# Performance work log

Hardware: AMD Instinct MI355X
Metric: run time of the kernel (lower is better)

## Reference

```python
import jax, jax.numpy as jnp
from jax import lax

D_MODEL = 1024
BATCH = 4
SEQ = 8192
DEPTH = 2

RW_HEADS = 8
RW_HEAD_DIM = 64
RW_WIDTH = RW_HEADS * RW_HEAD_DIM
RW_DECAY_RANK = 64
RW_ICLR_RANK = 64
RW_GATE_RANK = 128
RW_COLS = 3 * RW_WIDTH + RW_DECAY_RANK + RW_ICLR_RANK + RW_GATE_RANK
RW_GN_EPS = 64e-5
RET_HEADS = 4
RET_QK_DIM = 64
RET_V_DIM = 128
RET_QK_WIDTH = RET_HEADS * RET_QK_DIM
RET_V_WIDTH = RET_HEADS * RET_V_DIM
RET_COLS = 2 * RET_QK_WIDTH + 2 * RET_V_WIDTH
RET_CHUNK = 128
ROPE_BASE = 10000.0
SG_GROUPS = 4
SG_CHUNK = 128
SG_WIDTH = 512
SG_GROUP_DIM = SG_WIDTH // SG_GROUPS
SG_COLS = 2 * SG_WIDTH
N_BRANCH = 3
BRANCH_WIDTH = 512
GATE_COLS = N_BRANCH * D_MODEL
IN_COLS = RW_COLS + RET_COLS + SG_COLS + GATE_COLS
D_FF = 2816
CONV_WIDTH = 3
EPS = 1e-6


def rmsnorm(x, g):
    xf = x.astype(jnp.float32)
    y = xf * lax.rsqrt(jnp.mean(xf * xf, axis=-1, keepdims=True) + EPS) * g.astype(jnp.float32)
    return y.astype(x.dtype)


def rwkv7_scan(r, w, k, v, kk, a):
    B, S, H, N = r.shape

    def step(state, inp):
        r_t, w_t, k_t, v_t, kk_t, a_t = inp
        sa = jnp.einsum('bhvk,bhk->bhv', state, -kk_t)
        state = (state * w_t[:, :, None, :]
                 + sa[..., None] * (kk_t * a_t)[:, :, None, :]
                 + v_t[..., None] * k_t[:, :, None, :])
        y = jnp.einsum('bhvk,bhk->bhv', state, r_t)
        return state, y

    xs = tuple(jnp.moveaxis(t.astype(jnp.float32), 1, 0) for t in (r, w, k, v, kk, a))
    s0 = jnp.zeros((B, H, N, N), jnp.float32)
    _, ys = lax.scan(step, s0, xs)
    return jnp.moveaxis(ys, 0, 1)


def rwkv7_branch(p, mu, w0, w_up, a0, a_up, g_up, k_k, k_a, r_k, lnx_g, lnx_b):
    B, S, _ = p.shape
    p_prev = jnp.pad(p, ((0, 0), (1, 0), (0, 0)))[:, :S]
    p = p + mu * (p_prev - p)
    cuts = [RW_WIDTH, 2 * RW_WIDTH, 3 * RW_WIDTH, 3 * RW_WIDTH + RW_DECAY_RANK,
            3 * RW_WIDTH + RW_DECAY_RANK + RW_ICLR_RANK]
    r, k, v, wd, ad, gd = jnp.split(p, cuts, axis=-1)
    w = -jax.nn.softplus(-(w0 + jnp.tanh(wd) @ w_up)) - 0.5
    decay = jnp.exp(-jnp.exp(w.astype(jnp.float32)))
    a = jax.nn.sigmoid(a0 + ad @ a_up)
    g = jax.nn.sigmoid(gd) @ g_up
    kk = (k * k_k).astype(jnp.float32)
    k = k * (1.0 + (a - 1.0) * k_a)

    def heads(t):
        return t.reshape(B, S, RW_HEADS, RW_HEAD_DIM)

    r, k, v, decay, a, kk = map(heads, (r, k, v, decay, a, kk))
    kk = kk / jnp.maximum(jnp.sqrt(jnp.sum(kk * kk, axis=-1, keepdims=True)), 1e-12)
    y = rwkv7_scan(r, decay, k, v, kk, a)
    mean = jnp.mean(y, axis=-1, keepdims=True)
    var = jnp.mean(jnp.square(y - mean), axis=-1, keepdims=True)
    y = (y - mean) * lax.rsqrt(var + RW_GN_EPS) * lnx_g + lnx_b
    y = y + jnp.sum(r * k * r_k, axis=-1, keepdims=True) * v
    return (y.reshape(B, S, RW_WIDTH) * g).astype(p.dtype)


def rotary(t, cos, sin):
    t1, t2 = jnp.split(t, 2, axis=-1)
    c = cos[None, :, None, :]
    s = sin[None, :, None, :]
    return jnp.concatenate([t1 * c - t2 * s, t2 * c + t1 * s], axis=-1)


def retention_branch(p, cos, sin):
    B, S, _ = p.shape
    nC = S // RET_CHUNK
    q, k, v, g = jnp.split(p, [RET_QK_WIDTH, 2 * RET_QK_WIDTH, 2 * RET_QK_WIDTH + RET_V_WIDTH], axis=-1)
    q = rotary(q.reshape(B, S, RET_HEADS, RET_QK_DIM), cos, sin)
    k = rotary(k.reshape(B, S, RET_HEADS, RET_QK_DIM), cos, sin) * (RET_QK_DIM ** -0.5)
    v = v.reshape(B, S, RET_HEADS, RET_V_DIM)

    def chunks(t):
        return t.reshape(B, nC, RET_CHUNK, RET_HEADS, t.shape[-1]).transpose(0, 3, 1, 2, 4)

    qc, kc, vc = chunks(q), chunks(k), chunks(v)
    log_gamma = jnp.log(1.0 - 2.0 ** (-5.0 - jnp.arange(RET_HEADS, dtype=jnp.float32)))
    pos = jnp.arange(RET_CHUNK, dtype=jnp.float32)
    diff = pos[:, None] - pos[None, :]
    decay_in = jnp.where(diff[None] >= 0,
                         jnp.exp(jnp.maximum(diff, 0.0)[None] * log_gamma[:, None, None]), 0.0)
    scores = jnp.einsum('bhnid,bhnjd->bhnij', qc, kc) * decay_in[:, None]
    inner = jnp.einsum('bhnij,bhnje->bhnie', scores, vc)
    k_dec = jnp.exp((RET_CHUNK - 1.0 - pos)[None] * log_gamma[:, None])
    kv = jnp.einsum('bhnjd,bhnje,hj->nbhde', kc, vc, k_dec).astype(jnp.float32)
    chunk_decay = jnp.exp(RET_CHUNK * log_gamma)[None, :, None, None]

    def step(R, kv_n):
        return R * chunk_decay + kv_n, R

    _, R_prev = lax.scan(step, jnp.zeros((B, RET_HEADS, RET_QK_DIM, RET_V_DIM), jnp.float32), kv)
    q_dec = jnp.exp((pos + 1.0)[None] * log_gamma[:, None])
    cross = jnp.einsum('bhnid,nbhde,hi->bhnie', qc, R_prev, q_dec)
    y = (inner + cross).transpose(0, 2, 3, 1, 4).reshape(B, S, RET_HEADS, RET_V_DIM)
    y = y * lax.rsqrt(jnp.mean(y * y, axis=-1, keepdims=True) + EPS)
    return (y.reshape(B, S, RET_V_WIDTH) * jax.nn.silu(g)).astype(p.dtype)


def sgu_branch(p, ln_g, ln_b, w_s, b_s):
    B, S, _ = p.shape
    nC = S // SG_CHUNK
    z = jax.nn.gelu(p, approximate=False)
    u, v = jnp.split(z, 2, axis=-1)
    vf = v.astype(jnp.float32)
    mean = jnp.mean(vf, axis=-1, keepdims=True)
    var = jnp.mean(jnp.square(vf - mean), axis=-1, keepdims=True)
    v = ((vf - mean) * lax.rsqrt(var + EPS) * ln_g + ln_b).astype(p.dtype)
    vc = v.reshape(B, nC, SG_CHUNK, SG_GROUPS, SG_GROUP_DIM)
    causal = jnp.tril(jnp.ones((SG_CHUNK, SG_CHUNK), dtype=bool))
    w = jnp.where(causal[None], w_s, 0.0)
    mixed = jnp.einsum('gij,bnjgd->bnigd', w, vc) + b_s.T[:, :, None]
    return u * mixed.reshape(B, S, SG_WIDTH)


def conv_ffn(h, w_up, conv_w, conv_b, w_down):
    S = h.shape[1]
    u = h @ w_up
    up = jnp.pad(u, ((0, 0), (CONV_WIDTH - 1, 0), (0, 0)))
    c = conv_b
    for j in range(CONV_WIDTH):
        c = c + conv_w[j] * up[:, j:j + S]
    gate, val = jnp.split(c, 2, axis=-1)
    return (jax.nn.silu(gate) * val) @ w_down


def _normal(k, shape, scale):
    return scale * jax.random.normal(k, shape, jnp.float32)


def setup_inputs(seed: int = 0) -> dict:
    key = jax.random.key(seed)
    ks = jax.random.split(key, 32)
    L = DEPTH
    f32 = jnp.float32
    return {
        "x": jax.random.normal(ks[0], (BATCH, SEQ, D_MODEL), f32),
        "norm1_g": 1.0 + _normal(ks[1], (L, D_MODEL), 0.05),
        "w_in": _normal(ks[2], (L, D_MODEL, IN_COLS), D_MODEL ** -0.5),
        "rw_mu": jax.random.uniform(ks[3], (L, RW_COLS), f32),
        "rw_w0": jax.random.uniform(ks[4], (L, RW_WIDTH), f32, -6.0, 1.0),
        "rw_w_up": _normal(ks[5], (L, RW_DECAY_RANK, RW_WIDTH), 0.1 * RW_DECAY_RANK ** -0.5),
        "rw_a0": _normal(ks[6], (L, RW_WIDTH), 0.1),
        "rw_a_up": _normal(ks[7], (L, RW_ICLR_RANK, RW_WIDTH), 0.3 * RW_ICLR_RANK ** -0.5),
        "rw_g_up": _normal(ks[8], (L, RW_GATE_RANK, RW_WIDTH), RW_GATE_RANK ** -0.5),
        "rw_k_k": 0.85 + _normal(ks[9], (L, RW_WIDTH), 0.05),
        "rw_k_a": 1.0 + _normal(ks[10], (L, RW_WIDTH), 0.05),
        "rw_r_k": _normal(ks[11], (L, RW_HEADS, RW_HEAD_DIM), 0.1),
        "rw_lnx_g": 1.0 + _normal(ks[12], (L, RW_HEADS, RW_HEAD_DIM), 0.05),
        "rw_lnx_b": _normal(ks[13], (L, RW_HEADS, RW_HEAD_DIM), 0.02),
        "sg_ln_g": 1.0 + _normal(ks[14], (L, SG_WIDTH), 0.05),
        "sg_ln_b": _normal(ks[15], (L, SG_WIDTH), 0.02),
        "sg_w_s": _normal(ks[16], (L, SG_GROUPS, SG_CHUNK, SG_CHUNK), SG_CHUNK ** -0.5),
        "sg_b": 1.0 + _normal(ks[17], (L, SG_GROUPS, SG_CHUNK), 0.1),
        "w_branch": _normal(ks[18], (L, N_BRANCH, BRANCH_WIDTH, D_MODEL), BRANCH_WIDTH ** -0.5),
        "w_out": _normal(ks[19], (L, D_MODEL, D_MODEL), 0.5 * D_MODEL ** -0.5),
        "norm2_g": 1.0 + _normal(ks[20], (L, D_MODEL), 0.05),
        "ffn_w_up": _normal(ks[21], (L, D_MODEL, 2 * D_FF), D_MODEL ** -0.5),
        "ffn_conv_w": _normal(ks[22], (L, CONV_WIDTH, 2 * D_FF), CONV_WIDTH ** -0.5),
        "ffn_conv_b": _normal(ks[23], (L, 2 * D_FF), 0.02),
        "ffn_w_down": _normal(ks[24], (L, D_FF, D_MODEL), 0.5 * D_FF ** -0.5),
        "final_g": 1.0 + _normal(ks[25], (D_MODEL,), 0.05),
    }


def reference(x, norm1_g, w_in, rw_mu, rw_w0, rw_w_up, rw_a0, rw_a_up, rw_g_up, rw_k_k, rw_k_a,
              rw_r_k, rw_lnx_g, rw_lnx_b, sg_ln_g, sg_ln_b, sg_w_s, sg_b, w_branch, w_out,
              norm2_g, ffn_w_up, ffn_conv_w, ffn_conv_b, ffn_w_down, final_g):
    B, S, _ = x.shape
    inv_freq = 1.0 / (ROPE_BASE ** jnp.linspace(0.0, 1.0, RET_QK_DIM // 2, dtype=jnp.float32))
    ang = jnp.arange(S, dtype=jnp.float32)[:, None] * inv_freq[None, :]
    cos, sin = jnp.cos(ang), jnp.sin(ang)
    in_cuts = [RW_COLS, RW_COLS + RET_COLS, RW_COLS + RET_COLS + SG_COLS]
    for l in range(DEPTH):
        h = rmsnorm(x, norm1_g[l])
        p = h @ w_in[l]
        p_rw, p_ret, p_sg, gate_logits = jnp.split(p, in_cuts, axis=-1)
        y_rw = rwkv7_branch(p_rw, rw_mu[l], rw_w0[l], rw_w_up[l], rw_a0[l], rw_a_up[l], rw_g_up[l],
                            rw_k_k[l], rw_k_a[l], rw_r_k[l], rw_lnx_g[l], rw_lnx_b[l])
        y_ret = retention_branch(p_ret, cos, sin)
        y_sg = sgu_branch(p_sg, sg_ln_g[l], sg_ln_b[l], sg_w_s[l], sg_b[l])
        branches = jnp.stack([y_rw, y_ret, y_sg], axis=2)
        proj = jnp.einsum('bsgc,gcd->bsgd', branches, w_branch[l])
        gates = jax.nn.sigmoid(gate_logits.reshape(B, S, N_BRANCH, D_MODEL))
        x = x + jnp.sum(gates * proj, axis=2) @ w_out[l]
        x = x + conv_ffn(rmsnorm(x, norm2_g[l]), ffn_w_up[l], ffn_conv_w[l], ffn_conv_b[l], ffn_w_down[l])
    return rmsnorm(x, final_g)
```

## Files before the change

kernel.hip:

```cpp
#include <hip/hip_runtime.h>
#include <hip/hip_cooperative_groups.h>
#include <cstdio>
#include <cstdint>
namespace cg = cooperative_groups;

#ifndef COOP
#define COOP 1
#endif

#define DEV __device__ __forceinline__
typedef unsigned short u16;
typedef short bf16x8 __attribute__((ext_vector_type(8)));
typedef float f32x16 __attribute__((ext_vector_type(16)));

#define NTHR 512
#define NTOK 32768
#define SEQ 8192
#define DM 1024
#define INC 7424
#define DFF 2816
#define MiB (1048576ull)

#define OFF_ROPE (64ull * 1024)
#define OFF_RSTD (OFF_ROPE + 2 * MiB)
// ... 108 lines not shown
    *(u32x4*)(An + st_off + 192 * 72) = S.a3;
  }
  *(u32x4*)(Bn + st_off) = S.b0;
  *(u32x4*)(Bn + st_off + 64 * 72) = S.b1;
}
template <int MT>
DEV void g_compute(f32x16 (&acc)[MT][2], const u16* Ab, const u16* Bb) {
#pragma unroll
  for (int ks = 0; ks < 4; ++ks) {
    bf16x8 a[MT], b[2];
#pragma unroll
    for (int i = 0; i < MT; ++i) a[i] = *(const bf16x8*)(Ab + i * 32 * 72 + ks * 16);
#pragma unroll
    for (int j = 0; j < 2; ++j) b[j] = *(const bf16x8*)(Bb + j * 32 * 72 + ks * 16);
#pragma unroll
    for (int i = 0; i < MT; ++i)
#pragma unroll
      for (int j = 0; j < 2; ++j) acc[i][j] = __builtin_amdgcn_mfma_f32_32x32x16_bf16(a[i], b[j], acc[i][j], 0, 0, 0);
  }
}
template <int MT>
DEV void gemm_tile(f32x16 (&acc)[MT][2], const u16* A, long lda, int arow0, int azero_below, int arow_max,
                   const u16* B, long ldb, int K, u16* smem) {
  constexpr int TM = 128 * MT;
  constexpr int ASZ = TM * 72, BSZ = 128 * 72;
  constexpr int NA = TM / 64;
  const int tid = my_tid(), lane = tid & 63, wave = tid >> 6, wm = wave >> 1, wn = wave & 1;
  const int crow = tid >> 3, ckc = tid & 7;
  GStage<NA> s0, s1;
  const u16* Ak = A + ckc * 8;
  const int arow = arow0 + crow;
  const u16* bp0 = B + (long)crow * ldb + ckc * 8;
  const u16* bp1 = B + (long)(crow + 64) * ldb + ckc * 8;
  const int nk = K >> 6;
  const int arow_l = (wm * 32 * MT + (lane & 31)) * 72 + (lane >> 5) * 8;
  const int brow_l = (wn * 64 + (lane & 31)) * 72 + (lane >> 5) * 8;
  const int st_off = crow * 72 + ckc * 8;
  g_load<NA>(s0, Ak, lda, arow, azero_below, arow_max, bp0, bp1, 0);
  g_store<NA>(s0, smem, smem + ASZ, st_off);
  g_load<NA>(s1, Ak, lda, arow, azero_below, arow_max, bp0, bp1, 64);
  __syncthreads();
  for (int kt = 0; kt < nk; kt += 2) {
    if (kt + 2 < nk) g_load<NA>(s0, Ak, lda, arow, azero_below, arow_max, bp0, bp1, (kt + 2) * 64);
    g_compute<MT>(acc, smem + arow_l, smem + ASZ + brow_l);
    g_store<NA>(s1, smem + (ASZ + BSZ), smem + (ASZ + BSZ) + ASZ, st_off);
    __syncthreads();
    if (kt + 3 < nk) g_load<NA>(s1, Ak, lda, arow, azero_below, arow_max, bp0, bp1, (kt + 3) * 64);
    g_compute<MT>(acc, smem + (ASZ + BSZ) + arow_l, smem + (ASZ + BSZ) + ASZ + brow_l);
    if (kt + 2 < nk) g_store<NA>(s0, smem, smem + ASZ, st_off);
    __syncthreads();
  }
}
struct GStageB { u32x4 a0, a1, a2, a3, b0, b1, b2, b3; };
DEV void gb_load(GStageB& S, const u16* A, long lda, int arow, int azero_below, int arow_max, const u16* Bk, long ldb, int ko) {
  S.a0 = g_ld_a(A, lda, arow, azero_below, arow_max, ko);
  S.a1 = g_ld_a(A, lda, arow + 64, azero_below, arow_max, ko);
  S.a2 = g_ld_a(A, lda, arow + 128, azero_below, arow_max, ko);
  S.a3 = g_ld_a(A, lda, arow + 192, azero_below, arow_max, ko);
  S.b0 = *(const u32x4*)(Bk + ko);
  S.b1 = *(const u32x4*)(Bk + 64 * ldb + ko);
  S.b2 = *(const u32x4*)(Bk + 128 * ldb + ko);
  S.b3 = *(const u32x4*)(Bk + 192 * ldb + ko);
}
DEV void gb_store(const GStageB& S, u16* An, u16* Bn, int st_off) {
  *(u32x4*)(An + st_off) = S.a0;
  *(u32x4*)(An + st_off + 64 * 72) = S.a1;
  *(u32x4*)(An + st_off + 128 * 72) = S.a2;
  *(u32x4*)(An + st_off + 192 * 72) = S.a3;
  *(u32x4*)(Bn + st_off) = S.b0;
  *(u32x4*)(Bn + st_off + 64 * 72) = S.b1;
  *(u32x4*)(Bn + st_off + 128 * 72) = S.b2;
  *(u32x4*)(Bn + st_off + 192 * 72) = S.b3;
}
DEV void gb_compute(f32x16 (&acc)[2][4], const u16* Ab, const u16* Bb) {
#pragma unroll
  for (int ks = 0; ks < 4; ++ks) {
    bf16x8 a[2], b[4];
#pragma unroll
    for (int i = 0; i < 2; ++i) a[i] = *(const bf16x8*)(Ab + i * 32 * 72 + ks * 16);
#pragma unroll
    for (int j = 0; j < 4; ++j) b[j] = *(const bf16x8*)(Bb + j * 32 * 72 + ks * 16);
#pragma unroll
    for (int i = 0; i < 2; ++i)
#pragma unroll
      for (int j = 0; j < 4; ++j) acc[i][j] = __builtin_amdgcn_mfma_f32_32x32x16_bf16(a[i], b[j], acc[i][j], 0, 0, 0);
  }
}
DEV void gemm_big(f32x16 (&acc)[2][4], const u16* A, long lda, int arow0, int azero_below, int arow_max,
                  const u16* B, long ldb, int K, u16* smem) {
  constexpr int ASZ = 256 * 72, BSZ = 256 * 72;
  const int tid = my_tid(), lane = tid & 63, wave = tid >> 6, wm = wave >> 1, wn = wave & 1;
  const int crow = tid >> 3, ckc = tid & 7;
  const u16* Ak = A + ckc * 8;
  const int arow = arow0 + crow;
  const u16* Bk = B + (long)crow * ldb + ckc * 8;
  const int nk = K >> 6;
  const int arow_l = (wm * 64 + (lane & 31)) * 72 + (lane >> 5) * 8;
  const int brow_l = (wn * 128 + (lane & 31)) * 72 + (lane >> 5) * 8;
  const int st_off = crow * 72 + ckc * 8;
  GStageB s;
  gb_load(s, Ak, lda, arow, azero_below, arow_max, Bk, ldb, 0);
  gb_store(s, smem, smem + ASZ, st_off);
  __syncthreads();
  for (int kt = 0; kt < nk; ++kt) {
    const bool more = kt + 1 < nk;
    if (more) gb_load(s, Ak, lda, arow, azero_below, arow_max, Bk, ldb, (kt + 1) * 64);
    const u16* cb = smem + (kt & 1) * (ASZ + BSZ);
    gb_compute(acc, cb + arow_l, cb + ASZ + brow_l);
    if (more) {
      u16* nb_ = smem + ((kt + 1) & 1) * (ASZ + BSZ);
      gb_store(s, nb_, nb_ + ASZ, st_off);
    }
    __syncthreads();
  }
}
#define BIG_ROW(i, e) (wm * 64 + (i) * 32 + ((e) & 3) + 8 * ((e) >> 2) + 4 * (lane >> 5))
#define BIG_COL(j) (wn * 128 + (j) * 32 + (lane & 31))
#define ZERO_BIG(acc)                                   \
  _Pragma("unroll") for (int i_ = 0; i_ < 2; ++i_)      \
  _Pragma("unroll") for (int j_ = 0; j_ < 4; ++j_)      \
  _Pragma("unroll") for (int e_ = 0; e_ < 16; ++e_) acc[i_][j_][e_] = 0.f;

#define ACC_ROW(MT_, i, e) (wm * 32 * (MT_) + (i) * 32 + ((e) & 3) + 8 * ((e) >> 2) + 4 * (lane >> 5))
#define ACC_COL(j) (wn * 64 + (j) * 32 + (lane & 31))

DEV void tconv(const float* src, int K, int N, u16* dst, const float* scale, int mode, float* t, int bid, int nb) {
  const int tid = my_tid();
  const int KT = K >> 6, NT = N >> 6;
  for (int tt = bid; tt < KT * NT; tt += nb) {
    const int kt = tt % KT, nt = tt / KT;
    const int k0 = kt * 64, n0 = nt * 64;
    int sn0 = n0;
    if (mode == 1) { int j = n0 >> 8, c = n0 & 255; sn0 = (c < 128) ? (j * 128 + c) : (DFF + j * 128 + c - 128); }
    {
      const int kk = tid >> 6, n = tid & 63;
#pragma unroll
      for (int i = 0; i < 8; ++i) {
        int k = kk + 8 * i;
        float v = src[(long)(k0 + k) * N + sn0 + n];
        if (scale) v *= scale[k0 + k];
        t[k * 65 + n] = v;
      }
    }
    __syncthreads();
    {
      const int n = tid >> 3, k8 = tid & 7;
      float f[8];
#pragma unroll
      for (int j = 0; j < 8; ++j) f[j] = t[(k8 * 8 + j) * 65 + n];
      *(uint4*)(dst + (long)(n0 + n) * K + k0 + k8 * 8) = pack8(f);
    }
    __syncthreads();
  }
}

DEV void phase_prep(const Params& p, float* smf, int bid, int nb) {
  for (int l = 0; l < 2; ++l) {
    unsigned char* W = p.ws + OFF_W + (size_t)l * LW_BYTES;
    tconv(p.in[2] + (size_t)l * DM * INC, DM, INC, (u16*)(W + W_IN), p.in[1] + l * DM, 0, smf, bid, nb);
    for (int g = 0; g < 3; ++g)
      tconv(p.in[18] + (size_t)(l * 3 + g) * 512 * DM, 512, DM, (u16*)(W + W_BR) + (size_t)g * DM * 512, nullptr, 0, smf, bid, nb);
    tconv(p.in[19] + (size_t)l * DM * DM, DM, DM, (u16*)(W + W_OUT), nullptr, 0, smf, bid, nb);
    tconv(p.in[21] + (size_t)l * DM * 2 * DFF, DM, 2 * DFF, (u16*)(W + W_UP), p.in[20] + l * DM, 1, smf, bid, nb);
    tconv(p.in[24] + (size_t)l * DFF * DM, DFF, DM, (u16*)(W + W_DN), nullptr, 0, smf, bid, nb);
// ... 24 lines not shown
DEV void phase_norm(const float* x, u16* xb, float* rstd, int bid, int nb) {
  const int lane = my_tid() & 63, wave = my_tid() >> 6;
  for (int row = bid * 8 + wave; row < NTOK; row += nb * 8) {
    const float4* xr = (const float4*)(x + (size_t)row * DM);
    float4 v[4];
    float ss = 0.f;
#pragma unroll
    for (int i = 0; i < 4; ++i) {
      v[i] = xr[lane + 64 * i];
      ss += v[i].x * v[i].x + v[i].y * v[i].y + v[i].z * v[i].z + v[i].w * v[i].w;
    }
    ss = wave_sum(ss);
    if (lane == 0) rstd[row] = rsqrtf(ss * (1.0f / DM) + 1e-6f);
    uint2* o = (uint2*)(xb + (size_t)row * DM);
#pragma unroll
    for (int i = 0; i < 4; ++i) o[lane + 64 * i] = make_uint2(pack2(v[i].x, v[i].y), pack2(v[i].z, v[i].w));
  }
}
DEV void phase_final(float* x, const float* g, int bid, int nb) {
  const int lane = my_tid() & 63, wave = my_tid() >> 6;
  for (int row = bid * 8 + wave; row < NTOK; row += nb * 8) {
    float4* xr = (float4*)(x + (size_t)row * DM);
    const float4* gr = (const float4*)g;
    float4 v[4];
    float ss = 0.f;
#pragma unroll
    for (int i = 0; i < 4; ++i) {
      v[i] = xr[lane + 64 * i];
      ss += v[i].x * v[i].x + v[i].y * v[i].y + v[i].z * v[i].z + v[i].w * v[i].w;
    }
    ss = wave_sum(ss);
    float r = rsqrtf(ss * (1.0f / DM) + 1e-6f);
#pragma unroll
    for (int i = 0; i < 4; ++i) {
      float4 gg = gr[lane + 64 * i];
      xr[lane + 64 * i] = make_float4(v[i].x * r * gg.x, v[i].y * r * gg.y, v[i].z * r * gg.z, v[i].w * r * gg.w);
    }
  }
}

DEV void phase_inproj(const u16* xb, const float* rstd, const u16* wt, int N, u16* out, u16* smem, int bid, int nb) {
  const int tid = my_tid(), lane = tid & 63, wave = tid >> 6, wm = wave >> 1, wn = wave & 1;
  const int MTL = NTOK / 256, NTL = N / 256;
  for (int t = vbid(bid, nb); t < MTL * NTL; t += nb) {
    int m, n;
    tile_map(t, MTL, NTL, m, n);
    f32x16 acc[2][4];
    ZERO_BIG(acc);
    gemm_big(acc, xb, DM, m * 256, -(1 << 30), NTOK - 1, wt + (size_t)n * 256 * DM, DM, DM, smem);
#pragma unroll
    for (int i = 0; i < 2; ++i)
#pragma unroll
      for (int e = 0; e < 16; ++e) {
        int row = m * 256 + BIG_ROW(i, e);
        float rs = rstd[row];
#pragma unroll
        for (int j = 0; j < 4; ++j) {
          int col = n * 256 + BIG_COL(j);
          out[(size_t)row * N + col] = f2bf(acc[i][j][e] * rs);
        }
        if ((e & 3) == 3) __builtin_amdgcn_sched_barrier(0);
      }
  }
}

#define OPS_STRIDE ((size_t)NTOK * 512)
DEV void phase_rwprep(const Params& p, int l, u16* smem, int bid, int nb) {
  const int tid = my_tid(), lane = tid & 63, wave = tid >> 6, wm = wave >> 1, wn = wave & 1;
  const u16* prw = (const u16*)(p.ws + OFF_BIG + B_PRW);
  u16* ops = (u16*)(p.ws + OFF_BIG + B_OPS);
  unsigned char* W = p.ws + OFF_W + (size_t)l * LW_BYTES;
  const u16* wup = (const u16*)(W + W_RWUP);
  const u16* aup = (const u16*)(W + W_RAUP);
  const u16* gup = (const u16*)(W + W_RGUP);
  const float* mu = p.in[3] + l * 1792;
  const float* w0 = p.in[4] + l * 512;
  const float* a0 = p.in[6] + l * 512;
  u16* T = smem;
  for (int tile = bid; tile < NTOK / 128; tile += nb) {
    const int t0 = tile * 128;
    for (int c = tid; c < 128 * 224; c += NTHR) {
      int tok = c / 224, ch = (c % 224) * 8;
      int t = t0 + tok;
      float cur[8], prv[8], o[8];
      unpack8(*(const uint4*)(prw + (size_t)t * 1792 + ch), cur);
      if ((t & (SEQ - 1)) != 0) unpack8(*(const uint4*)(prw + (size_t)(t - 1) * 1792 + ch), prv);
      else {
#pragma unroll
        for (int j = 0; j < 8; ++j) prv[j] = 0.f;
      }
      float4 m0 = *(const float4*)(mu + ch), m1 = *(const float4*)(mu + ch + 4);
      float mm[8] = {m0.x, m0.y, m0.z, m0.w, m1.x, m1.y, m1.z, m1.w};
#pragma unroll
      for (int j = 0; j < 8; ++j) o[j] = cur[j] + mm[j] * (prv[j] - cur[j]);
      if (ch < 1536) {
        int arr = ch >> 9;
        *(uint4*)(ops + arr * OPS_STRIDE + (size_t)t * 512 + (ch & 511)) = pack8(o);
      } else {
        int cc = ch - 1536;
        if (cc < 64) {
#pragma unroll
          for (int j = 0; j < 8; ++j) o[j] = tanhf(o[j]);
        } else if (cc >= 128) {
#pragma unroll
          for (int j = 0; j < 8; ++j) o[j] = sigmoidf_(o[j]);
        }
        *(uint4*)(T + tok * 264 + cc) = pack8(o);
      }
    }
    __syncthreads();
    for (int nbk = 0; nbk < 4; ++nbk) {
      const int arow = (wm * 32 + (lane & 31)) * 264 + (lane >> 5) * 8;
      const int bn = nbk * 128 + wn * 64 + (lane & 31);
#pragma unroll 1
      for (int which = 0; which < 3; ++which) {
// ... 45 lines not shown
struct ScanStage {
  float* W; float* KK; float* BB; float* KP; float* RR; float* VV; float* YY;
};
template <int PASS>
DEV void phase_scan(const Params& p, int l, float* smf, int bid, int nb) {
  const int tid = my_tid();
  const int half = tid >> 8, tu = tid & 255;
  const u16* ops = (const u16*)(p.ws + OFF_BIG + B_OPS);
  float* PL = (float*)(p.ws + OFF_BIG + B_PL);
  const float* SIN = (const float*)(p.ws + OFF_BIG + B_SINIT);
  u16* yrw = (u16*)(p.ws + OFF_BIG + B_YRW);
  const float* k_k = p.in[9] + l * 512;
  const float* k_a = p.in[10] + l * 512;
  const float* r_k = p.in[11] + l * 512;
  const float* lng = p.in[12] + l * 512;
  const float* lnb = p.in[13] + l * 512;
  float* base = smf + half * (7 * TS * 64);
  float* sW = base; float* sKK = base + TS * 64; float* sB = base + 2 * TS * 64; float* sKP = base + 3 * TS * 64;
  float* sR = base + 4 * TS * 64; float* sV = base + 5 * TS * 64; float* sY = base + 6 * TS * 64;
  const int ss = tu >> 3, c8 = tu & 7;
  const int ks = tu & 7, rp = tu >> 3;
  for (int u2 = bid; u2 < 256; u2 += nb) {
    const int u = u2 * 2 + half;
    const int bh = u >> 4, c = u & 15;
    const int b = bh >> 3, h = bh & 7;
    const int tok0 = b * SEQ + c * 512;
    const int chb = h * 64 + c8 * 8;
    float S0[8], S1[8], Q0[8], Q1[8];
    if (PASS == 1) {
#pragma unroll
      for (int j = 0; j < 8; ++j) {
        S0[j] = 0.f; S1[j] = 0.f;
        Q0[j] = (ks * 8 + j == 2 * rp) ? 1.f : 0.f;
        Q1[j] = (ks * 8 + j == 2 * rp + 1) ? 1.f : 0.f;
      }
    } else {
      const float* si = SIN + (size_t)u * 4096;
      float4 x0 = *(const float4*)(si + (2 * rp) * 64 + ks * 8), x1 = *(const float4*)(si + (2 * rp) * 64 + ks * 8 + 4);
      float4 y0 = *(const float4*)(si + (2 * rp + 1) * 64 + ks * 8), y1 = *(const float4*)(si + (2 * rp + 1) * 64 + ks * 8 + 4);
      S0[0] = x0.x; S0[1] = x0.y; S0[2] = x0.z; S0[3] = x0.w; S0[4] = x1.x; S0[5] = x1.y; S0[6] = x1.z; S0[7] = x1.w;
      S1[0] = y0.x; S1[1] = y0.y; S1[2] = y0.z; S1[3] = y0.w; S1[4] = y1.x; S1[5] = y1.y; S1[6] = y1.z; S1[7] = y1.w;
#pragma unroll
      for (int j = 0; j < 8; ++j) { Q0[j] = 0.f; Q1[j] = 0.f; }
    }
    float kkc[8], kac[8], rkc[8];
    {
      float4 q0 = *(const float4*)(k_k + chb), q1 = *(const float4*)(k_k + chb + 4);
      kkc[0] = q0.x; kkc[1] = q0.y; kkc[2] = q0.z; kkc[3] = q0.w; kkc[4] = q1.x; kkc[5] = q1.y; kkc[6] = q1.z; kkc[7] = q1.w;
      q0 = *(const float4*)(k_a + chb); q1 = *(const float4*)(k_a + chb + 4);
      kac[0] = q0.x; kac[1] = q0.y; kac[2] = q0.z; kac[3] = q0.w; kac[4] = q1.x; kac[5] = q1.y; kac[6] = q1.z; kac[7] = q1.w;
      q0 = *(const float4*)(r_k + chb); q1 = *(const float4*)(r_k + chb + 4);
      rkc[0] = q0.x; rkc[1] = q0.y; rkc[2] = q0.z; rkc[3] = q0.w; rkc[4] = q1.x; rkc[5] = q1.y; rkc[6] = q1.z; rkc[7] = q1.w;
    }
    for (int sc = 0; sc < 512 / TS; ++sc) {
      const size_t o = (size_t)(tok0 + sc * TS + ss) * 512 + chb;
      float fr[8], fk[8], fv[8], fa[8], fe[8];
      unpack8(*(const uint4*)(ops + 0 * OPS_STRIDE + o), fr);
      unpack8(*(const uint4*)(ops + 1 * OPS_STRIDE + o), fk);
      unpack8(*(const uint4*)(ops + 2 * OPS_STRIDE + o), fv);
      unpack8(*(const uint4*)(ops + 3 * OPS_STRIDE + o), fa);
      unpack8(*(const uint4*)(ops + 4 * OPS_STRIDE + o), fe);
      uint4 graw = make_uint4(0, 0, 0, 0);
      if (PASS == 3) graw = *(const uint4*)(ops + 5 * OPS_STRIDE + o);
      float kk[8], kp[8], ssq = 0.f, bon = 0.f;
#pragma unroll
      for (int j = 0; j < 8; ++j) {
        kk[j] = fk[j] * kkc[j];
        ssq += kk[j] * kk[j];
        kp[j] = fk[j] * (1.f + (fa[j] - 1.f) * kac[j]);
        bon += fr[j] * kp[j] * rkc[j];
      }
      ssq = red8(ssq);
      bon = red8(bon);
      const float inv = 1.f / fmaxf(sqrtf(ssq), 1e-12f);
      float fw[8], fb[8];
#pragma unroll
      for (int j = 0; j < 8; ++j) {
        kk[j] *= inv;
        fb[j] = fa[j] * kk[j];
        fw[j] = __expf(-fe[j]);
      }
      {
        const int so = ss * 64 + c8 * 8;
        *(float4*)(sW + so) = make_float4(fw[0], fw[1], fw[2], fw[3]); *(float4*)(sW + so + 4) = make_float4(fw[4], fw[5], fw[6], fw[7]);
        *(float4*)(sKK + so) = make_float4(kk[0], kk[1], kk[2], kk[3]); *(float4*)(sKK + so + 4) = make_float4(kk[4], kk[5], kk[6], kk[7]);
        *(float4*)(sB + so) = make_float4(fb[0], fb[1], fb[2], fb[3]); *(float4*)(sB + so + 4) = make_float4(fb[4], fb[5], fb[6], fb[7]);
        *(float4*)(sKP + so) = make_float4(kp[0], kp[1], kp[2], kp[3]); *(float4*)(sKP + so + 4) = make_float4(kp[4], kp[5], kp[6], kp[7]);
        *(float4*)(sV + so) = make_float4(fv[0], fv[1], fv[2], fv[3]); *(float4*)(sV + so + 4) = make_float4(fv[4], fv[5], fv[6], fv[7]);
        if (PASS == 3) {
          *(float4*)(sR + so) = make_float4(fr[0], fr[1], fr[2], fr[3]); *(float4*)(sR + so + 4) = make_float4(fr[4], fr[5], fr[6], fr[7]);
        }
      }
      __syncthreads();
      for (int s = 0; s < TS; ++s) {
        const int so = s * 64 + ks * 8;
        float4 t0 = *(const float4*)(sW + so), t1 = *(const float4*)(sW + so + 4);
        float w[8] = {t0.x, t0.y, t0.z, t0.w, t1.x, t1.y, t1.z, t1.w};
        t0 = *(const float4*)(sKK + so); t1 = *(const float4*)(sKK + so + 4);
        float kq[8] = {t0.x, t0.y, t0.z, t0.w, t1.x, t1.y, t1.z, t1.w};
        t0 = *(const float4*)(sB + so); t1 = *(const float4*)(sB + so + 4);
        float bq[8] = {t0.x, t0.y, t0.z, t0.w, t1.x, t1.y, t1.z, t1.w};
        t0 = *(const float4*)(sKP + so); t1 = *(const float4*)(sKP + so + 4);
        float kpq[8] = {t0.x, t0.y, t0.z, t0.w, t1.x, t1.y, t1.z, t1.w};
        const float2 vv = *(const float2*)(sV + s * 64 + 2 * rp);
        float sa0 = 0.f, sa1 = 0.f;
#pragma unroll
        for (int j = 0; j < 8; ++j) { sa0 += S0[j] * kq[j]; sa1 += S1[j] * kq[j]; }
        sa0 = red8(sa0); sa1 = red8(sa1);
#pragma unroll
        for (int j = 0; j < 8; ++j) {
          S0[j] = S0[j] * w[j] - sa0 * bq[j] + vv.x * kpq[j];
          S1[j] = S1[j] * w[j] - sa1 * bq[j] + vv.y * kpq[j];
        }
        if (PASS == 1) {
          float pa0 = 0.f, pa1 = 0.f;
#pragma unroll
          for (int j = 0; j < 8; ++j) { pa0 += Q0[j] * kq[j]; pa1 += Q1[j] * kq[j]; }
          pa0 = red8(pa0); pa1 = red8(pa1);
#pragma unroll
          for (int j = 0; j < 8; ++j) {
            Q0[j] = Q0[j] * w[j] - pa0 * bq[j];
            Q1[j] = Q1[j] * w[j] - pa1 * bq[j];
          }
        } else {
          t0 = *(const float4*)(sR + so); t1 = *(const float4*)(sR + so + 4);
          float rq[8] = {t0.x, t0.y, t0.z, t0.w, t1.x, t1.y, t1.z, t1.w};
          float y0 = 0.f, y1 = 0.f;
#pragma unroll
          for (int j = 0; j < 8; ++j) { y0 += S0[j] * rq[j]; y1 += S1[j] * rq[j]; }
          y0 = red8(y0); y1 = red8(y1);
          if (ks == 0) *(float2*)(sY + s * 64 + 2 * rp) = make_float2(y0, y1);
        }
      }
      __syncthreads();
      if (PASS == 3) {
        const int so = ss * 64 + c8 * 8;
        float4 y0 = *(const float4*)(sY + so), y1 = *(const float4*)(sY + so + 4);
        float y[8] = {y0.x, y0.y, y0.z, y0.w, y1.x, y1.y, y1.z, y1.w};
        float sm = 0.f;
#pragma unroll
        for (int j = 0; j < 8; ++j) sm += y[j];
        const float mean = red8(sm) * (1.f / 64.f);
        float sv = 0.f;
#pragma unroll
        for (int j = 0; j < 8; ++j) { y[j] -= mean; sv += y[j] * y[j]; }
        const float var = red8(sv) * (1.f / 64.f);
// ... 357 lines not shown

DEV void phase_merge(const Params& p, int l, u16* smem, int bid, int nb) {
  const int tid = my_tid(), lane = tid & 63, wave = tid >> 6, wm = wave >> 1, wn = wave & 1;
  const u16* xb = (const u16*)(p.ws + OFF_XB);
  const float* rstd = (const float*)(p.ws + OFF_RSTD);
  unsigned char* W = p.ws + OFF_W + (size_t)l * LW_BYTES;
  const u16* win = (const u16*)(W + W_IN);
  const u16* wbr = (const u16*)(W + W_BR);
  u16* M = (u16*)(p.ws + OFF_BIG + B_M);
  const int MTL = NTOK / 128, NTL = DM / 128;
  for (int t = vbid(bid, nb); t < MTL * NTL; t += nb) {
    int m, n;
    tile_map(t, MTL, NTL, m, n);
    f32x16 ms[1][2];
#pragma unroll
    for (int j = 0; j < 2; ++j)
#pragma unroll
      for (int e = 0; e < 16; ++e) ms[0][j][e] = 0.f;
    for (int g = 0; g < 3; ++g) {
      const u16* yg = (const u16*)(p.ws + OFF_BIG + (g == 0 ? B_YRW : (g == 1 ? B_YRET : B_YSG)));
      f32x16 ab[1][2], ag[1][2];
#pragma unroll
      for (int j = 0; j < 2; ++j)
#pragma unroll
        for (int e = 0; e < 16; ++e) { ab[0][j][e] = 0.f; ag[0][j][e] = 0.f; }
      gemm_tile<1>(ab, yg, 512, m * 128, -(1 << 30), NTOK - 1, wbr + ((size_t)g * DM + n * 128) * 512, 512, 512, smem);
      gemm_tile<1>(ag, xb, DM, m * 128, -(1 << 30), NTOK - 1, win + ((size_t)(4352 + g * DM + n * 128)) * DM, DM, DM, smem);
#pragma unroll
      for (int e = 0; e < 16; ++e) {
        const float rs = rstd[m * 128 + ACC_ROW(1, 0, e)];
#pragma unroll
        for (int j = 0; j < 2; ++j) ms[0][j][e] += sigmoidf_(ag[0][j][e] * rs) * ab[0][j][e];
        if ((e & 3) == 3) __builtin_amdgcn_sched_barrier(0);
      }
    }
#pragma unroll
    for (int e = 0; e < 16; ++e) {
      const size_t row = m * 128 + ACC_ROW(1, 0, e);
#pragma unroll
      for (int j = 0; j < 2; ++j) M[row * DM + n * 128 + ACC_COL(j)] = f2bf(ms[0][j][e]);
    }
  }
}

DEV void phase_resgemm(const u16* A, int K, const u16* wt, const float* xin, float* xout, u16* smem, int bid, int nb) {
  const int tid = my_tid(), lane = tid & 63, wave = tid >> 6, wm = wave >> 1, wn = wave & 1;
  const int MTL = NTOK / 256, NTL = DM / 256;
  for (int t = vbid(bid, nb); t < MTL * NTL; t += nb) {
    int m, n;
    tile_map(t, MTL, NTL, m, n);
    f32x16 acc[2][4];
    ZERO_BIG(acc);
    gemm_big(acc, A, K, m * 256, -(1 << 30), NTOK - 1, wt + (size_t)n * 256 * K, K, K, smem);
#pragma unroll
    for (int i = 0; i < 2; ++i)
#pragma unroll
      for (int e = 0; e < 16; ++e) {
        const size_t row = m * 256 + BIG_ROW(i, e);
#pragma unroll
        for (int j = 0; j < 4; ++j) {
          const size_t o = row * DM + n * 256 + BIG_COL(j);
          xout[o] = xin[o] + acc[i][j][e];
        }
        if ((e & 3) == 3) __builtin_amdgcn_sched_barrier(0);
      }
  }
}

DEV void phase_ffnup(const Params& p, int l, u16* smem, int bid, int nb) {
  const int tid = my_tid(), lane = tid & 63, wave = tid >> 6, wm = wave >> 1, wn = wave & 1;
  const u16* xb = (const u16*)(p.ws + OFF_XB);
  const float* rstd = (const float*)(p.ws + OFF_RSTD);
  const u16* wup = (const u16*)(p.ws + OFF_W + (size_t)l * LW_BYTES + W_UP);
  u16* act = (u16*)(p.ws + OFF_BIG + B_ACT);
  const float* cw = p.in[22] + (size_t)l * 3 * 2 * DFF;
  const float* cb = p.in[23] + (size_t)l * 2 * DFF;
  u16* U = smem;
  const int MPB = 33;
  const int MTL = 4 * MPB, NTL = DFF / 128;
  for (int t = vbid(bid, nb); t < MTL * NTL; t += nb) {
    int m, n;
    tile_map(t, MTL, NTL, m, n);
    const int b = m / MPB, mi = m % MPB;
    const int tokbase = b * SEQ + mi * 254 - 2;
    f32x16 acc[2][4];
    ZERO_BIG(acc);
    gemm_big(acc, xb, DM, tokbase, b * SEQ, NTOK - 1, wup + (size_t)n * 256 * DM, DM, DM, smem);
#pragma unroll
    for (int i = 0; i < 2; ++i)
#pragma unroll
      for (int e = 0; e < 16; ++e) {
        const int r = BIG_ROW(i, e);
        int tk = tokbase + r; tk = tk < 0 ? 0 : (tk > NTOK - 1 ? NTOK - 1 : tk);
        const float rs = rstd[tk];
#pragma unroll
        for (int j = 0; j < 4; ++j) U[r * 264 + BIG_COL(j)] = f2bf(acc[i][j][e] * rs);
      }
    __syncthreads();
    {
      const int c = tid & 127, rg = tid >> 7;
      const int gcol = n * 128 + c, vcol = DFF + n * 128 + c;
      const float wg0 = cw[gcol], wg1 = cw[2 * DFF + gcol], wg2 = cw[4 * DFF + gcol], bg = cb[gcol];
      const float wv0 = cw[vcol], wv1 = cw[2 * DFF + vcol], wv2 = cw[4 * DFF + vcol], bv = cb[vcol];
      const int r0 = 2 + rg * 64;
      const int rend = (r0 + 64 > 256) ? 256 : r0 + 64;
      float g2 = bf2f(U[(r0 - 2) * 264 + c]), g1 = bf2f(U[(r0 - 1) * 264 + c]);
      float v2 = bf2f(U[(r0 - 2) * 264 + 128 + c]), v1 = bf2f(U[(r0 - 1) * 264 + 128 + c]);
      const int tend = (b + 1) * SEQ;
      for (int r = r0; r < rend; ++r) {
        const float g0 = bf2f(U[r * 264 + c]), v0 = bf2f(U[r * 264 + 128 + c]);
        const float cg = bg + wg0 * g2 + wg1 * g1 + wg2 * g0;
        const float cv = bv + wv0 * v2 + wv1 * v1 + wv2 * v0;
        const int tk = tokbase + r;
        if (tk < tend) act[(size_t)tk * DFF + n * 128 + c] = f2bf(siluf_(cg) * cv);
        g2 = g1; g1 = g0; v2 = v1; v1 = v0;
      }
    }
    __syncthreads();
// ... 41 lines not shown
        const float k = pf[512 + ch] * (1.f - mu[512 + ch]);
        const float v = pf[1024 + ch] * (1.f - mu[1024 + ch]);
        const float* aup = p.in[7] + (size_t)l * 64 * 512;
        const float* gup = p.in[8] + (size_t)l * 128 * 512;
        float al = p.in[6][l * 512 + ch], g = 0.f;
        for (int j = 0; j < 64; ++j) al += smf[j] * aup[j * 512 + ch];
        for (int j = 0; j < 128; ++j) g += smf[64 + j] * gup[j * 512 + ch];
        const float a = sigmoidf_(al);
        const float kp = k * (1.f + (a - 1.f) * p.in[10][l * 512 + ch]);
        const float s = wave_sum(kp * r);
        const float bon = wave_sum(r * kp * p.in[11][l * 512 + ch]);
        const float y = v * s;
        const float mean = wave_sum(y) * (1.f / 64.f);
        const float d = y - mean;
        const float var = wave_sum(d * d) * (1.f / 64.f);
        const float o = (d * rsqrtf(var + 64e-5f) * p.in[12][l * 512 + ch] + p.in[13][l * 512 + ch] + bon * v) * g;
        yrw[t0 * 512 + ch] = f2bf(o);
      }
    } else {
      const int h = hh - 8;
      float part = 0.f;
      if (tid < 64) part = pf[1792 + h * 64 + tid] * pf[1792 + 256 + h * 64 + tid];
      if (tid < 64) { part = wave_sum(part); if (lane == 0) smf[0] = part * 0.125f; }
      __syncthreads();
      const float s = smf[0];
      float y = 0.f;
      if (tid < 128) y = s * pf[1792 + 512 + h * 128 + tid];
      float q = wave_sum(y * y);
      if (tid < 128 && lane == 0) smf[1 + (tid >> 6)] = q;
      __syncthreads();
      if (tid < 128) {
        const float ms = (smf[1] + smf[2]) * (1.f / 128.f);
        const float g = pf[1792 + 1024 + h * 128 + tid];
        yret[t0 * 512 + h * 128 + tid] = f2bf(y * rsqrtf(ms + 1e-6f) * siluf_(g));
      }
    }
  }
}

#define NPHASE 32
template <int ph>
DEV void run_phase(const Params& p, unsigned char* smraw, int bid, int nb) {
  u16* smem = (u16*)smraw;
  float* smf = (float*)smraw;
  float* xo = p.out;
  u16* xb = (u16*)(p.ws + OFF_XB);
  float* rstd = (float*)(p.ws + OFF_RSTD);
  if (ph == 0) { phase_prep(p, smf, bid, nb); return; }
  if (ph == NPHASE - 1) { phase_final(xo, p.in[25], bid, nb); return; }
  const int l = (ph - 1) / 15, s = (ph - 1) % 15;
  const float* xcur = (l == 0) ? p.in[0] : xo;
  unsigned char* W = p.ws + OFF_W + (size_t)l * LW_BYTES;
  switch (s) {
    case 0: phase_norm(xcur, xb, rstd, bid, nb); first_tok_proj(p, l, xcur, bid, nb); break;
    case 1: phase_inproj(xb, rstd, (const u16*)(W + W_IN), 1792, (u16*)(p.ws + OFF_BIG + B_PRW), smem, bid, nb); break;
    case 2: phase_rwprep(p, l, smem, bid, nb); break;
    case 3: phase_scan<1>(p, l, smf, bid, nb); break;
    case 4: phase_scanprop(p, smf, bid, nb); break;
    case 5: phase_scan<3>(p, l, smf, bid, nb); break;
    case 6: phase_inproj(xb, rstd, (const u16*)(W + W_IN) + (size_t)1792 * DM, 2560, (u16*)(p.ws + OFF_BIG + B_PRS), smem, bid, nb); break;
    case 7:
      for (int u = bid; u < 1024; u += nb) ret_kv_unit(p, u, smem);
      for (int u = bid; u < 256; u += nb) sgu_unit(p, l, u, smem);
      break;
    case 8: phase_retprefix(p, bid, nb); break;
    case 9:
      for (int u = bid; u < 1024; u += nb) ret_out_unit(p, u, smem);
      first_tok_fix(p, l, smf, nb - 1 - bid, nb);
      break;
    case 10: phase_merge(p, l, smem, bid, nb); break;
    case 11: phase_resgemm((const u16*)(p.ws + OFF_BIG + B_M), DM, (const u16*)(W + W_OUT), xcur, xo, smem, bid, nb); break;
    case 12: phase_norm(xo, xb, rstd, bid, nb); break;
    case 13: phase_ffnup(p, l, smem, bid, nb); break;
    case 14: phase_resgemm((const u16*)(p.ws + OFF_BIG + B_ACT), DFF, (const u16*)(W + W_DN), xo, xo, smem, bid, nb); break;
  }
}

DEV void gsync(unsigned* ctr, unsigned& target) {
  asm volatile("s_waitcnt vmcnt(0)" ::: "memory");
  __syncthreads();
  if (my_tid() == 0) {
    target += gridDim.x;
    __builtin_amdgcn_fence(__ATOMIC_RELEASE, "agent");
    asm volatile("s_waitcnt vmcnt(0)" ::: "memory");
    __hip_atomic_fetch_add(ctr, 1u, __ATOMIC_RELAXED, __HIP_MEMORY_SCOPE_AGENT);
    while (__hip_atomic_load(ctr, __ATOMIC_RELAXED, __HIP_MEMORY_SCOPE_AGENT) < target) __builtin_amdgcn_s_sleep(2);
    __builtin_amdgcn_fence(__ATOMIC_ACQUIRE, "agent");
    asm volatile("s_waitcnt vmcnt(0)" ::: "memory");
  }
  __syncthreads();
}

#if COOP
template <int PH>
DEV void run_seq(const Params& p, unsigned char* smraw, cg::grid_group& grid, unsigned& target) {
  int bid_ = blockIdx.x;
  asm volatile("" : "+s"(bid_));
  run_phase<PH>(p, smraw, bid_, gridDim.x);
  if constexpr (PH + 1 < NPHASE) {
    if constexpr (PH == 0) grid.sync();
    else gsync((unsigned*)p.ws, target);
    run_seq<PH + 1>(p, smraw, grid, target);
  }
}
__global__ void __launch_bounds__(NTHR) mega(Params p) {
  __shared__ __align__(16) unsigned char smraw[147456];
  cg::grid_group grid = cg::this_grid();
  unsigned target = 0;
  run_seq<0>(p, smraw, grid, target);
}
#else
// ... 38 lines not shown
```

Before: 7.113 ms.

## Stage GEMM epilogues through LDS, prefetch scan operands, reschedule loads

```diff
diff --git a/kernel.hip b/kernel.hip
--- a/kernel.hip
+++ b/kernel.hip
@@ -184,21 +184,27 @@
   }
 }
 struct GStageB { u32x4 a0, a1, a2, a3, b0, b1, b2, b3; };
-DEV void gb_load(GStageB& S, const u16* A, long lda, int arow, int azero_below, int arow_max, const u16* Bk, long ldb, int ko) {
-  S.a0 = g_ld_a(A, lda, arow, azero_below, arow_max, ko);
-  S.a1 = g_ld_a(A, lda, arow + 64, azero_below, arow_max, ko);
-  S.a2 = g_ld_a(A, lda, arow + 128, azero_below, arow_max, ko);
-  S.a3 = g_ld_a(A, lda, arow + 192, azero_below, arow_max, ko);
+DEV const u16* g_rowptr(const u16* A, long lda, int g, int arow_max) {
+  g = g < 0 ? 0 : g;
+  g = g > arow_max ? arow_max : g;
+  return A + (long)g * lda;
+}
+DEV void gb_load(GStageB& S, const u16* A, long lda, int arow, int arow_max, const u16* Bk, long ldb, int ko) {
+  S.a0 = *(const u32x4*)(g_rowptr(A, lda, arow, arow_max) + ko);
+  S.a1 = *(const u32x4*)(g_rowptr(A, lda, arow + 64, arow_max) + ko);
+  S.a2 = *(const u32x4*)(g_rowptr(A, lda, arow + 128, arow_max) + ko);
+  S.a3 = *(const u32x4*)(g_rowptr(A, lda, arow + 192, arow_max) + ko);
   S.b0 = *(const u32x4*)(Bk + ko);
   S.b1 = *(const u32x4*)(Bk + 64 * ldb + ko);
   S.b2 = *(const u32x4*)(Bk + 128 * ldb + ko);
   S.b3 = *(const u32x4*)(Bk + 192 * ldb + ko);
 }
-DEV void gb_store(const GStageB& S, u16* An, u16* Bn, int st_off) {
-  *(u32x4*)(An + st_off) = S.a0;
-  *(u32x4*)(An + st_off + 64 * 72) = S.a1;
-  *(u32x4*)(An + st_off + 128 * 72) = S.a2;
-  *(u32x4*)(An + st_off + 192 * 72) = S.a3;
+DEV void gb_store(const GStageB& S, u16* An, u16* Bn, int st_off, int arow, int azero_below) {
+  const u32x4 zero = {0u, 0u, 0u, 0u};
+  *(u32x4*)(An + st_off) = (arow < azero_below) ? zero : S.a0;
+  *(u32x4*)(An + st_off + 64 * 72) = (arow + 64 < azero_below) ? zero : S.a1;
+  *(u32x4*)(An + st_off + 128 * 72) = (arow + 128 < azero_below) ? zero : S.a2;
+  *(u32x4*)(An + st_off + 192 * 72) = (arow + 192 < azero_below) ? zero : S.a3;
   *(u32x4*)(Bn + st_off) = S.b0;
   *(u32x4*)(Bn + st_off + 64 * 72) = S.b1;
   *(u32x4*)(Bn + st_off + 128 * 72) = S.b2;
@@ -231,17 +237,19 @@
   const int brow_l = (wn * 128 + (lane & 31)) * 72 + (lane >> 5) * 8;
   const int st_off = crow * 72 + ckc * 8;
   GStageB s;
-  gb_load(s, Ak, lda, arow, azero_below, arow_max, Bk, ldb, 0);
-  gb_store(s, smem, smem + ASZ, st_off);
+  gb_load(s, Ak, lda, arow, arow_max, Bk, ldb, 0);
+  gb_store(s, smem, smem + ASZ, st_off, arow, azero_below);
   __syncthreads();
   for (int kt = 0; kt < nk; ++kt) {
     const bool more = kt + 1 < nk;
-    if (more) gb_load(s, Ak, lda, arow, azero_below, arow_max, Bk, ldb, (kt + 1) * 64);
+    if (more) gb_load(s, Ak, lda, arow, arow_max, Bk, ldb, (kt + 1) * 64);
+    __builtin_amdgcn_sched_barrier(0);
     const u16* cb = smem + (kt & 1) * (ASZ + BSZ);
     gb_compute(acc, cb + arow_l, cb + ASZ + brow_l);
+    __builtin_amdgcn_sched_barrier(0);
     if (more) {
       u16* nb_ = smem + ((kt + 1) & 1) * (ASZ + BSZ);
-      gb_store(s, nb_, nb_ + ASZ, st_off);
+      gb_store(s, nb_, nb_ + ASZ, st_off, arow, azero_below);
     }
     __syncthreads();
   }
@@ -372,15 +380,19 @@
     for (int i = 0; i < 2; ++i)
 #pragma unroll
       for (int e = 0; e < 16; ++e) {
-        int row = m * 256 + BIG_ROW(i, e);
-        float rs = rstd[row];
-#pragma unroll
-        for (int j = 0; j < 4; ++j) {
-          int col = n * 256 + BIG_COL(j);
-          out[(size_t)row * N + col] = f2bf(acc[i][j][e] * rs);
-        }
-        if ((e & 3) == 3) __builtin_amdgcn_sched_barrier(0);
-      }
+        const int r = BIG_ROW(i, e);
+        const float rs = rstd[m * 256 + r];
+#pragma unroll
+        for (int j = 0; j < 4; ++j) smem[r * 264 + BIG_COL(j)] = f2bf(acc[i][j][e] * rs);
+      }
+    __syncthreads();
+#pragma unroll 4
+    for (int k = 0; k < 16; ++k) {
+      const int c = tid + NTHR * k;
+      const int r = c >> 5, cc = c & 31;
+      *(uint4*)(out + (size_t)(m * 256 + r) * N + n * 256 + cc * 8) = *(const uint4*)(smem + r * 264 + cc * 8);
+    }
+    __syncthreads();
   }
 }
 
@@ -532,16 +544,34 @@
       q0 = *(const float4*)(r_k + chb); q1 = *(const float4*)(r_k + chb + 4);
       rkc[0] = q0.x; rkc[1] = q0.y; rkc[2] = q0.z; rkc[3] = q0.w; rkc[4] = q1.x; rkc[5] = q1.y; rkc[6] = q1.z; rkc[7] = q1.w;
     }
+    uint4 pr_r, pr_k, pr_v, pr_a, pr_e, pr_g = make_uint4(0, 0, 0, 0);
+    {
+      const size_t o0 = (size_t)(tok0 + ss) * 512 + chb;
+      pr_r = *(const uint4*)(ops + 0 * OPS_STRIDE + o0);
+      pr_k = *(const uint4*)(ops + 1 * OPS_STRIDE + o0);
+      pr_v = *(const uint4*)(ops + 2 * OPS_STRIDE + o0);
+      pr_a = *(const uint4*)(ops + 3 * OPS_STRIDE + o0);
+      pr_e = *(const uint4*)(ops + 4 * OPS_STRIDE + o0);
+      if (PASS == 3) pr_g = *(const uint4*)(ops + 5 * OPS_STRIDE + o0);
+    }
     for (int sc = 0; sc < 512 / TS; ++sc) {
       const size_t o = (size_t)(tok0 + sc * TS + ss) * 512 + chb;
       float fr[8], fk[8], fv[8], fa[8], fe[8];
-      unpack8(*(const uint4*)(ops + 0 * OPS_STRIDE + o), fr);
-      unpack8(*(const uint4*)(ops + 1 * OPS_STRIDE + o), fk);
-      unpack8(*(const uint4*)(ops + 2 * OPS_STRIDE + o), fv);
-      unpack8(*(const uint4*)(ops + 3 * OPS_STRIDE + o), fa);
-      unpack8(*(const uint4*)(ops + 4 * OPS_STRIDE + o), fe);
-      uint4 graw = make_uint4(0, 0, 0, 0);
-      if (PASS == 3) graw = *(const uint4*)(ops + 5 * OPS_STRIDE + o);
+      unpack8(pr_r, fr);
+      unpack8(pr_k, fk);
+      unpack8(pr_v, fv);
+      unpack8(pr_a, fa);
+      unpack8(pr_e, fe);
+      const uint4 graw = pr_g;
+      if (sc + 1 < 512 / TS) {
+        const size_t o1 = o + (size_t)TS * 512;
+        pr_r = *(const uint4*)(ops + 0 * OPS_STRIDE + o1);
+        pr_k = *(const uint4*)(ops + 1 * OPS_STRIDE + o1);
+        pr_v = *(const uint4*)(ops + 2 * OPS_STRIDE + o1);
+        pr_a = *(const uint4*)(ops + 3 * OPS_STRIDE + o1);
+        pr_e = *(const uint4*)(ops + 4 * OPS_STRIDE + o1);
+        if (PASS == 3) pr_g = *(const uint4*)(ops + 5 * OPS_STRIDE + o1);
+      }
       float kk[8], kp[8], ssq = 0.f, bon = 0.f;
 #pragma unroll
       for (int j = 0; j < 8; ++j) {
@@ -572,6 +602,7 @@
         }
       }
       __syncthreads();
+#pragma unroll 2
       for (int s = 0; s < TS; ++s) {
         const int so = s * 64 + ks * 8;
         float4 t0 = *(const float4*)(sW + so), t1 = *(const float4*)(sW + so + 4);
@@ -1035,18 +1066,28 @@
     f32x16 acc[2][4];
     ZERO_BIG(acc);
     gemm_big(acc, A, K, m * 256, -(1 << 30), NTOK - 1, wt + (size_t)n * 256 * K, K, K, smem);
-#pragma unroll
-    for (int i = 0; i < 2; ++i)
+    float* F = (float*)smem;
+#pragma unroll
+    for (int i = 0; i < 2; ++i) {
 #pragma unroll
       for (int e = 0; e < 16; ++e) {
-        const size_t row = m * 256 + BIG_ROW(i, e);
-#pragma unroll
-        for (int j = 0; j < 4; ++j) {
-          const size_t o = row * DM + n * 256 + BIG_COL(j);
-          xout[o] = xin[o] + acc[i][j][e];
-        }
-        if ((e & 3) == 3) __builtin_amdgcn_sched_barrier(0);
-      }
+        const int lr = wm * 32 + (e & 3) + 8 * (e >> 2) + 4 * (lane >> 5);
+#pragma unroll
+        for (int j = 0; j < 4; ++j) F[lr * 260 + BIG_COL(j)] = acc[i][j][e];
+      }
+      __syncthreads();
+#pragma unroll 4
+      for (int k = 0; k < 16; ++k) {
+        const int c = tid + NTHR * k;
+        const int lr = c >> 6, cc = c & 63;
+        const size_t row = (size_t)m * 256 + (lr >> 5) * 64 + i * 32 + (lr & 31);
+        const size_t o = row * DM + n * 256 + cc * 4;
+        const float4 v = *(const float4*)(F + lr * 260 + cc * 4);
+        const float4 x = *(const float4*)(xin + o);
+        *(float4*)(xout + o) = make_float4(x.x + v.x, x.y + v.y, x.z + v.z, x.w + v.w);
+      }
+      __syncthreads();
+    }
   }
 }
 
@@ -1194,11 +1235,11 @@
   const float* xcur = (l == 0) ? p.in[0] : xo;
   unsigned char* W = p.ws + OFF_W + (size_t)l * LW_BYTES;
   switch (s) {
-    case 0: phase_norm(xcur, xb, rstd, bid, nb); first_tok_proj(p, l, xcur, bid, nb); break;
+    case 0: phase_norm(xcur, xb, rstd, bid, nb); break;
     case 1: phase_inproj(xb, rstd, (const u16*)(W + W_IN), 1792, (u16*)(p.ws + OFF_BIG + B_PRW), smem, bid, nb); break;
     case 2: phase_rwprep(p, l, smem, bid, nb); break;
     case 3: phase_scan<1>(p, l, smf, bid, nb); break;
-    case 4: phase_scanprop(p, smf, bid, nb); break;
+    case 4: phase_scanprop(p, smf, bid, nb); first_tok_proj(p, l, xcur, nb - 1 - bid, nb); break;
     case 5: phase_scan<3>(p, l, smf, bid, nb); break;
     case 6: phase_inproj(xb, rstd, (const u16*)(W + W_IN) + (size_t)1792 * DM, 2560, (u16*)(p.ws + OFF_BIG + B_PRS), smem, bid, nb); break;
     case 7:
```

Measured after the change: 6.978 ms. No clear change (-1.9%).
